# Kernel tuning notes

Measured on AMD Instinct MI355X. Metric: run time of the kernel, lower is better.

The kernel has to match this reference:

```python
import math
import jax, jax.numpy as jnp
from jax import lax
import numpy as np

D_MODEL = 1024
BATCH = 32
SEQ = 256
DEPTH = 1
DEC_BATCH = 4
DEC_SEQ = 2048
PAST_LEN = 512

GRID_W = 64
HEAD_DIM = 64
A_HEADS = 8
A_QK = A_HEADS * 2 * HEAD_DIM
A_V = A_HEADS * 2 * HEAD_DIM
B_HEADS = 16
B_KV_HEADS = 4
B_GROUP = B_HEADS // B_KV_HEADS
B_Q = B_HEADS * HEAD_DIM
B_KVW = B_KV_HEADS * HEAD_DIM
WINDOW = 128
BLOCK = 128
N_IN = 2 * A_QK + A_V + B_Q + 2 * B_KVW + 2 * D_MODEL
D_FF = 2816
N_MOD = 6
EPS = 1e-6
ROPE_BASE = 10000.0
NEG = -1e30


def _rmsnorm(x, g):
    xf = x.astype(jnp.float32)
    y = xf * lax.rsqrt(jnp.mean(xf * xf, axis=-1, keepdims=True) + EPS)
    return (y * g.astype(jnp.float32)).astype(x.dtype)


def _axial_rope(x):
    T = x.shape[1]
    rows = T // GRID_W
    row = jnp.repeat(jnp.arange(rows), GRID_W).astype(jnp.float32)
    col = jnp.tile(jnp.arange(GRID_W), rows).astype(jnp.float32)
    quarter = HEAD_DIM // 4
    freqs = ROPE_BASE ** (-jnp.arange(quarter, dtype=jnp.float32) / quarter)
    bshape = (1, T) + (1,) * (x.ndim - 3) + (quarter,)
    ang_r = (row[:, None] * freqs).reshape(bshape)
    ang_c = (col[:, None] * freqs).reshape(bshape)

    def rot(xh, ang):
        x1, x2 = xh[..., :quarter], xh[..., quarter:]
        cos, sin = jnp.cos(ang), jnp.sin(ang)
        return jnp.concatenate([x1 * cos - x2 * sin, x2 * cos + x1 * sin], axis=-1)

    xf = x.astype(jnp.float32)
    half = HEAD_DIM // 2
    out = jnp.concatenate([rot(xf[..., :half], ang_r), rot(xf[..., half:], ang_c)], axis=-1)
    return out.astype(x.dtype)


def _diff_attend(q, k, v, lam):
    B, T = q.shape[:2]
    nb = T // BLOCK
    qb = q.reshape(B, nb, BLOCK, A_HEADS, 2, HEAD_DIM).swapaxes(0, 1)
    scale = HEAD_DIM ** -0.5

    def one(qi):
        s = jnp.einsum("bqhcd,bkhcd->bhcqk", qi, k).astype(jnp.float32) * scale
        p = jax.nn.softmax(s, axis=-1)
        a = (p[:, :, 0] - lam * p[:, :, 1]).astype(v.dtype)
        return jnp.einsum("bhqk,bkhe->bqhe", a, v)

    out = lax.map(one, qb)
    return out.swapaxes(0, 1).reshape(B, T, A_HEADS, 2 * HEAD_DIM)


def _window_attend(q, k_ctx, v_ctx, sink, k_lat, v_lat):
    B, T = q.shape[:2]
    nb = T // BLOCK
    n_ctx = k_ctx.shape[1]
    scale = HEAD_DIM ** -0.5
    qb = q.reshape(B, nb, BLOCK, B_KV_HEADS, B_GROUP, HEAD_DIM).swapaxes(0, 1)
    sink_col = jnp.broadcast_to(sink.astype(jnp.float32).reshape(1, B_KV_HEADS, B_GROUP, 1, 1),
                                (B, B_KV_HEADS, B_GROUP, BLOCK, 1))
    local = k_lat is not None
    if local:
        pad = ((0, 0), (BLOCK, BLOCK), (0, 0), (0, 0))
        kpad = jnp.pad(k_lat, pad)
        vpad = jnp.pad(v_lat, pad)
        rel = jnp.arange(3 * BLOCK)[None, :] - BLOCK - jnp.arange(BLOCK)[:, None]
        band = jnp.abs(rel) <= WINDOW

    def one(args):
        i, qi = args
        s_ctx = jnp.einsum("bqgrd,bkgd->bgrqk", qi, k_ctx).astype(jnp.float32) * scale
        if local:
            kb = lax.dynamic_slice_in_dim(kpad, i * BLOCK, 3 * BLOCK, axis=1)
            vb = lax.dynamic_slice_in_dim(vpad, i * BLOCK, 3 * BLOCK, axis=1)
            s_loc = jnp.einsum("bqgrd,bkgd->bgrqk", qi, kb).astype(jnp.float32) * scale
            kpos = i * BLOCK - BLOCK + jnp.arange(3 * BLOCK)
            valid = band & ((kpos >= 0) & (kpos < T))[None, :]
            s_loc = jnp.where(valid, s_loc, NEG)
            p = jax.nn.softmax(jnp.concatenate([s_loc, s_ctx, sink_col], axis=-1), axis=-1)
            p = p.astype(v_ctx.dtype)
            n_loc = 3 * BLOCK
            out = (jnp.einsum("bgrqk,bkgd->bqgrd", p[..., :n_loc], vb)
                   + jnp.einsum("bgrqk,bkgd->bqgrd", p[..., n_loc:n_loc + n_ctx], v_ctx))
        else:
            p = jax.nn.softmax(jnp.concatenate([s_ctx, sink_col], axis=-1), axis=-1)
            p = p.astype(v_ctx.dtype)
            out = jnp.einsum("bgrqk,bkgd->bqgrd", p[..., :n_ctx], v_ctx)
        return out

    out = lax.map(one, (jnp.arange(nb), qb))
    return out.swapaxes(0, 1).reshape(B, T, B_HEADS, HEAD_DIM)


def _layer(x, mod, ctx_kv, lambda_init, norm1_g, w_in, qn_a, kn_a, lq1, lk1, lq2, lk2, subln_g,
           qn_b, kn_b, sink, w_oa, w_ob, w_out, norm2_g, w_gate, w_up, w_down):
    B, T = x.shape[:2]
    sh1, sc1, g1, sh2, sc2, g2 = jnp.split(mod, N_MOD, axis=-1)
    h = _rmsnorm(x, norm1_g) * (1 + sc1) + sh1
    proj = h @ w_in
    offs = list(np.cumsum([A_QK, A_QK, A_V, B_Q, B_KVW, B_KVW, D_MODEL]))
    qa, ka, va, qb, kb, vb, ga, gb = jnp.split(proj, offs, axis=-1)
    qa = _rmsnorm(qa.reshape(B, T, A_HEADS, 2, HEAD_DIM), qn_a)
    ka = _rmsnorm(ka.reshape(B, T, A_HEADS, 2, HEAD_DIM), kn_a)
    va = va.reshape(B, T, A_HEADS, 2 * HEAD_DIM)
    qb = _rmsnorm(qb.reshape(B, T, B_HEADS, HEAD_DIM), qn_b)
    kb = _rmsnorm(kb.reshape(B, T, B_KV_HEADS, HEAD_DIM), kn_b)
    vb = vb.reshape(B, T, B_KV_HEADS, HEAD_DIM)
    f32 = lambda a: a.astype(jnp.float32)
    lam = (jnp.exp(jnp.sum(f32(lq1) * f32(lk1))) - jnp.exp(jnp.sum(f32(lq2) * f32(lk2)))
           + lambda_init)
    if ctx_kv is None:
        oa = _diff_attend(qa, ka, va, lam)
        ob = _window_attend(qb, kb, vb, sink, None, None)
        new_kv = (ka, va, kb, vb)
    else:
        cka, cva, ckb, cvb = ctx_kv
        qa, ka, qb, kb = _axial_rope(qa), _axial_rope(ka), _axial_rope(qb), _axial_rope(kb)
        oa = _diff_attend(qa, jnp.concatenate([ka, cka], axis=1),
                          jnp.concatenate([va, cva], axis=1), lam)
        ob = _window_attend(qb, ckb, cvb, sink, kb, vb)
        new_kv = None
    oa = _rmsnorm(oa, subln_g) * (1.0 - lambda_init)
    oa = oa.reshape(B, T, A_V) @ w_oa
    ob = ob.reshape(B, T, B_Q) @ w_ob
    merged = jax.nn.sigmoid(ga) * oa + jax.nn.sigmoid(gb) * ob
    x = x + g1 * (merged @ w_out)
    h2 = _rmsnorm(x, norm2_g) * (1 + sc2) + sh2
    x = x + g2 * ((jax.nn.silu(h2 @ w_gate) * (h2 @ w_up)) @ w_down)
    return x, new_kv


def setup_inputs(seed: int = 0) -> dict:
    key = jax.random.key(seed)
    ks = jax.random.split(key, 32)
    n = lambda k, s: jax.random.normal(k, s, jnp.float32)
    gain = lambda k, s: 1.0 + 0.02 * n(k, s)
    L = DEPTH
    return {
        "x_prompt": n(ks[0], (BATCH, SEQ, D_MODEL)),
        "x_sample": n(ks[1], (DEC_BATCH, DEC_SEQ, D_MODEL)),
        "cache_diff_k": n(ks[2], (DEC_BATCH, L, PAST_LEN, A_HEADS, 2, HEAD_DIM)),
        "cache_diff_v": n(ks[3], (DEC_BATCH, L, PAST_LEN, A_HEADS, 2 * HEAD_DIM)),
        "cache_win_k": n(ks[4], (DEC_BATCH, L, PAST_LEN, B_KV_HEADS, HEAD_DIM)),
        "cache_win_v": n(ks[5], (DEC_BATCH, L, PAST_LEN, B_KV_HEADS, HEAD_DIM)),
        "c": n(ks[6], (DEC_BATCH, D_MODEL)),
        "c_ctx": n(ks[7], (D_MODEL,)),
        "w_ada": 0.3 * D_MODEL ** -0.5 * n(ks[8], (L, D_MODEL, N_MOD * D_MODEL)),
        "b_ada": 0.02 * n(ks[9], (L, N_MOD * D_MODEL)),
        "norm1_g": gain(ks[10], (L, D_MODEL)),
        "w_in": D_MODEL ** -0.5 * n(ks[11], (L, D_MODEL, N_IN)),
        "qn_a": gain(ks[12], (L, HEAD_DIM)),
        "kn_a": gain(ks[13], (L, HEAD_DIM)),
        "lambda_q1": 0.1 * n(ks[14], (L, HEAD_DIM)),
        "lambda_k1": 0.1 * n(ks[15], (L, HEAD_DIM)),
        "lambda_q2": 0.1 * n(ks[16], (L, HEAD_DIM)),
        "lambda_k2": 0.1 * n(ks[17], (L, HEAD_DIM)),
        "subln_g": gain(ks[18], (L, 2 * HEAD_DIM)),
        "qn_b": gain(ks[19], (L, HEAD_DIM)),
        "kn_b": gain(ks[20], (L, HEAD_DIM)),
        "sink": 0.5 * n(ks[21], (L, B_HEADS)),
        "w_oa": A_V ** -0.5 * n(ks[22], (L, A_V, D_MODEL)),
        "w_ob": B_Q ** -0.5 * n(ks[23], (L, B_Q, D_MODEL)),
        "w_out": D_MODEL ** -0.5 * n(ks[24], (L, D_MODEL, D_MODEL)),
        "norm2_g": gain(ks[25], (L, D_MODEL)),
        "w_gate": D_MODEL ** -0.5 * n(ks[26], (L, D_MODEL, D_FF)),
        "w_up": D_MODEL ** -0.5 * n(ks[27], (L, D_MODEL, D_FF)),
        "w_down": D_FF ** -0.5 * n(ks[28], (L, D_FF, D_MODEL)),
    }


def reference(x_prompt, x_sample, cache_diff_k, cache_diff_v, cache_win_k, cache_win_v, c, c_ctx,
              w_ada, b_ada, norm1_g, w_in, qn_a, kn_a, lambda_q1, lambda_k1, lambda_q2, lambda_k2,
              subln_g, qn_b, kn_b, sink, w_oa, w_ob, w_out, norm2_g, w_gate, w_up, w_down):
    xp, xs = x_prompt, x_sample
    dk, dv, wk, wv = [], [], [], []
    for l in range(DEPTH):
        lambda_init = 0.8 - 0.6 * math.exp(-0.3 * l)
        mod_ctx = (jax.nn.silu(c_ctx) @ w_ada[l] + b_ada[l])[None, None, :]
        mod_lat = (jax.nn.silu(c) @ w_ada[l] + b_ada[l])[:, None, :]
        wts = (lambda_init, norm1_g[l], w_in[l], qn_a[l], kn_a[l], lambda_q1[l], lambda_k1[l],
               lambda_q2[l], lambda_k2[l], subln_g[l], qn_b[l], kn_b[l], sink[l], w_oa[l], w_ob[l],
               w_out[l], norm2_g[l], w_gate[l], w_up[l], w_down[l])
        xp, kv = _layer(xp, mod_ctx, None, *wts)
        dk.append(kv[0]); dv.append(kv[1]); wk.append(kv[2]); wv.append(kv[3])
        ctx = (cache_diff_k[:, l], cache_diff_v[:, l], cache_win_k[:, l], cache_win_v[:, l])
        xs, _ = _layer(xs, mod_lat, ctx, *wts)
    new_diff_k = jnp.stack(dk, axis=1)
    new_diff_v = jnp.stack(dv, axis=1)
    new_win_k = jnp.stack(wk, axis=1)
    new_win_v = jnp.stack(wv, axis=1)
    return (xp, xs, new_diff_k, new_diff_v, new_win_k, new_win_v)
```

## Files before the change

kernel.hip:

```cpp
#include <hip/hip_runtime.h>
#include <hip/hip_cooperative_groups.h>
#include <cstdio>
#include <cstdint>
namespace cg = cooperative_groups;
namespace pg8 {
#define PG8_LAS __attribute__((address_space(3)))
typedef unsigned short bf16_t;
typedef short bf16x8 __attribute__((ext_vector_type(8)));
typedef float f32x4 __attribute__((ext_vector_type(4)));
typedef unsigned u32x4 __attribute__((ext_vector_type(4)));
constexpr int BM = 256, BK = 64, HALF = 128, HTB = HALF * BK * 2  , STAGE_BYTES = 8 * HTB, NXCD = 8, WGM = 4;

__host__ __device__ __forceinline__ int lds_byte(int r, int c) { const int st = (r >> 4) * 2 + (c >> 5), rr = r & 15, cc = c & 31, ob = rr * 64 + cc * 2; return st * 1024 + (ob ^ (((ob >> 9) & 1) << 5)); }
__host__ __device__ __forceinline__ void stage_rc(int b, int& R, int& C) { const int st = b / 1024, sb = b % 1024, swz = sb ^ (((sb >> 9) & 1) << 5); R = (st >> 1) * 16 + swz / 64; C = (st & 1) * 32 + (swz % 64) / 2; }
__host__ __device__ __forceinline__ int perm32(int rho) { const int n = rho >> 4, i = rho & 15; return 8 * (i >> 2) + 4 * n + (i & 3); }

struct Unit { int pm, pn; };
struct Gemm { const bf16_t* A; const bf16_t* Bt; int M, N, K; };

struct StaticOrder {
    int nM, nN, nwg, G, c;
    __host__ __device__ void init(int M, int N, int G_, int c_) { nM = M / BM; nN = N / BM; nwg = nM * nN; G = G_; c = c_; }
    __host__ __device__ bool next(int i, Unit& u) const {
        const long L = (long)i * G + c; if (L >= nwg) return false;
// ... 324 lines not shown
                    for (int bj = 0; bj < 2; ++bj) { const int col = 128 * bj + 32 * wc + 8 * fq; const f32x4 v0 = acc[ai][bj][m][0], v1 = acc[ai][bj][m][1];
                        u32x4 o; o.x = pk2(v0.x, v0.y); o.y = pk2(v0.z, v0.w); o.z = pk2(v1.x, v1.y); o.w = pk2(v1.z, v1.w);
                        *(u32x4*)(dst + (size_t)row * dstS + col) = o;
                        if (fo) { *(f32x4*)(fo + (size_t)row * dstS + col) = v0; *(f32x4*)(fo + (size_t)row * dstS + col + 4) = v1; } } }
        } else {
            bf16_t* dst = G + m0 * 2048 + (pn - 18) * 256;
#pragma unroll
            for (int ai = 0; ai < 2; ++ai)
#pragma unroll
                for (int m = 0; m < 4; ++m) { const int row = 128 * ai + 64 * wr + 16 * m + fr;
#pragma unroll
                    for (int bj = 0; bj < 2; ++bj) { const int col = 128 * bj + 32 * wc + 8 * fq; const f32x4 v0 = acc[ai][bj][m][0], v1 = acc[ai][bj][m][1];
                        u32x4 o; o.x = pk2(sigmoidf_(v0.x), sigmoidf_(v0.y)); o.y = pk2(sigmoidf_(v0.z), sigmoidf_(v0.w)); o.z = pk2(sigmoidf_(v1.x), sigmoidf_(v1.y)); o.w = pk2(sigmoidf_(v1.z), sigmoidf_(v1.w));
                        *(u32x4*)(dst + (size_t)row * 2048 + col) = o; } }
        }
    }
};
template <int MODE> struct EpiC8 {
    static constexpr bool PERM = true, AFTER_DRAIN = false;
    const bf16_t* G; float* T1; bf16_t* OB; const float* xp; const float* xs; const float* mod; float* X1;
    DI void operator()(const f32x4 (&acc)[2][2][4][2], const Unit& u, int wr, int wc, int fr, int fq) const {
        asm volatile("" : "+v"(fr), "+v"(fq));
        const int pn = u.pn, pm = u.pm; const size_t m0 = (size_t)pm * 256;
        const float* md = mod + (pm < 32 ? 0 : 1 + ((pm - 32) >> 3)) * 6144;
#pragma unroll
        for (int ai = 0; ai < 2; ++ai)
#pragma unroll
            for (int m = 0; m < 4; ++m) { const size_t row = m0 + 128 * ai + 64 * wr + 16 * m + fr;
                if (MODE == 4) { const int col = 128 * pn + 32 * wc + 8 * fq;
                    const f32x4 g0 = acc[ai][0][m][0], g1 = acc[ai][0][m][1], u0 = acc[ai][1][m][0], u1 = acc[ai][1][m][1];
                    u32x4 o; o.x = pk2(g0.x * sigmoidf_(g0.x) * u0.x, g0.y * sigmoidf_(g0.y) * u0.y); o.y = pk2(g0.z * sigmoidf_(g0.z) * u0.z, g0.w * sigmoidf_(g0.w) * u0.w);
                    o.z = pk2(g1.x * sigmoidf_(g1.x) * u1.x, g1.y * sigmoidf_(g1.y) * u1.y); o.w = pk2(g1.z * sigmoidf_(g1.z) * u1.z, g1.w * sigmoidf_(g1.w) * u1.w);
                    *(u32x4*)(OB + row * FF + col) = o;
                } else {
#pragma unroll
                    for (int bj = 0; bj < 2; ++bj) { const int col = 256 * pn + 128 * bj + 32 * wc + 8 * fq; const f32x4 v0 = acc[ai][bj][m][0], v1 = acc[ai][bj][m][1];
                        if (MODE == 0 || MODE == 1) {
                            const u32x4 gq = *(const u32x4*)(G + row * 2048 + (MODE == 1 ? 1024 : 0) + col);
                            const f32x4 ga = {bflo(gq.x), bfhi(gq.x), bflo(gq.y), bfhi(gq.y)}, gb = {bflo(gq.z), bfhi(gq.z), bflo(gq.w), bfhi(gq.w)};
                            bf16_t* T1b = (bf16_t*)T1;
                            if (MODE == 0) { const f32x4 t0 = ga * v0, t1 = gb * v1; u32x4 o; o.x = pk2(t0.x, t0.y); o.y = pk2(t0.z, t0.w); o.z = pk2(t1.x, t1.y); o.w = pk2(t1.z, t1.w); *(u32x4*)(T1b + row * D + col) = o; }
                            else { const u32x4 tq = *(const u32x4*)(T1b + row * D + col);
                                const f32x4 r0 = (f32x4){bflo(tq.x), bfhi(tq.x), bflo(tq.y), bfhi(tq.y)} + ga * v0, r1 = (f32x4){bflo(tq.z), bfhi(tq.z), bflo(tq.w), bfhi(tq.w)} + gb * v1;
                                u32x4 o; o.x = pk2(r0.x, r0.y); o.y = pk2(r0.z, r0.w); o.z = pk2(r1.x, r1.y); o.w = pk2(r1.z, r1.w); *(u32x4*)(OB + row * D + col) = o; }
                        } else if (MODE == 2) {
                            const int c0 = 256 * pn + 128 * bj + 32 * wc + 4 * fq;
                            const float* xr = row < MP ? xp + row * D : xs + (row - MP) * D;
                            const f32x4 g0 = *(const f32x4*)(md + 2048 + c0), g1 = *(const f32x4*)(md + 2048 + c0 + 16);
                            *(f32x4*)(X1 + row * D + c0) = *(const f32x4*)(xr + c0) + g0 * v0; *(f32x4*)(X1 + row * D + c0 + 16) = *(const f32x4*)(xr + c0 + 16) + g1 * v1;
                        } else {
                            const int c0 = 256 * pn + 128 * bj + 32 * wc + 4 * fq;
                            const f32x4 g0 = *(const f32x4*)(md + 5120 + c0), g1 = *(const f32x4*)(md + 5120 + c0 + 16);
                            float* xo = X1 + row * D + c0;
                            const f32x4 a0 = *(const f32x4*)xo, a1 = *(const f32x4*)(xo + 16);
                            *(f32x4*)xo = a0 + g0 * v0; *(f32x4*)(xo + 16) = a1 + g1 * v1;
                        } } } }
    }
};

DI float max3_(float a, float b, float c) { float r; asm("v_max3_f32 %0, %1, %2, %3" : "=v"(r) : "v"(a), "v"(b), "v"(c)); return r; }
template <int MODE>
DI void attn_unit(LAS unsigned char* lds, const bf16_t* Qw, bf16_t* Ow, const bf16_t* Kt, const bf16_t* Vt, int ra0, int ra1, int rb0, int rb1,
                  int qpos0, bool band, float sink_l2, float lam, const float* subg, int tid, int wave) {
    constexpr int KW = MODE == 0 ? 128 : 64, DV = KW, KS = MODE == 0 ? 1024 : 256;
    constexpr int KRS = KW * 2 + 16, VRS = DV * 2 + 64, KBYTES = 64 * KRS, VBYTES = 64 * VRS, VOFF = 2 * KBYTES;
    constexpr int CH = KW / 8, NL = 64 * CH / 512, NDV = DV / 32;
    constexpr float THR = 8.f;
    const int lane = tid & 63, h = lane >> 5, r = lane & 31;
    const int kc = MODE == 0 ? 64 * (wave >> 2) : 0;
    const int grp = wave >> 2;
    bf16x8 qf[4];
#pragma unroll
    for (int s = 0; s < 4; ++s) qf[s] = *(const bf16x8*)(Qw + (size_t)r * 1024 + 16 * s + 8 * h);
    f32x16 o[NDV], zero16, negm;
#pragma unroll
    for (int i = 0; i < 16; ++i) { zero16[i] = 0.f; negm[i] = 0.f; }
#pragma unroll
    for (int d = 0; d < NDV; ++d) o[d] = zero16;
    float mref = 0.f, lrun = 0.f; bool started = false, pact = false;
    bf16x8 pf[2][2];
#pragma unroll
    for (int a = 0; a < 2; ++a)
#pragma unroll
        for (int b = 0; b < 2; ++b) pf[a][b] = (bf16x8){0, 0, 0, 0, 0, 0, 0, 0};
    const int na = ra1 - ra0, nt = na + (rb1 - rb0);
    u32x4 kreg[NL], vreg[NL];
    const int q4 = (lane & 15) >> 2, p4 = lane & 3, blk = (lane >> 4) & 1;
    const unsigned goff = (unsigned)((tid / CH) * KS + (tid % CH) * 8) * 2u;
    const unsigned lks = (unsigned)((tid / CH) * KRS + (tid % CH) * 16), lvs = (unsigned)((tid / CH) * VRS + (tid % CH) * 16);
#define AT_KEY0(it) ((((it) < na) ? (ra0 + (it)) : (rb0 + (it) - na)) * 64)
#define AT_ACTIVE(key0_) (!((MODE == 1) && band && (key0_) < 2048) || (((key0_) + 63 >= qpos0 - 128) && ((key0_) <= qpos0 + 159)))
#define AT_GLOAD(it) do { const int key0_ = AT_KEY0(it); const char* kb_ = (const char*)(Kt + (size_t)key0_ * KS); const char* vb_ = (const char*)(Vt + (size_t)key0_ * KS); \
        _Pragma("unroll") for (int i_ = 0; i_ < NL; ++i_) { kreg[i_] = *(const u32x4*)(kb_ + (size_t)i_ * (512 / CH) * KS * 2 + goff); vreg[i_] = *(const u32x4*)(vb_ + (size_t)i_ * (512 / CH) * KS * 2 + goff); } } while (0)
#define AT_LSTORE(kb, vb) do { _Pragma("unroll") for (int i_ = 0; i_ < NL; ++i_) { \
        *(LAS u32x4*)(lds + (kb) * KBYTES + i_ * (512 / CH) * KRS + lks) = kreg[i_]; *(LAS u32x4*)(lds + VOFF + (vb) * VBYTES + i_ * (512 / CH) * VRS + lvs) = vreg[i_]; } } while (0)
#define AT_VREADK(F, ks) do { _Pragma("unroll") for (int d_ = 0; d_ < NDV; ++d_) { const LAS unsigned char* a_ = vbase + (16 * (ks)) * VRS + 64 * d_; \
        const s16x4 lo_ = vtr(a_), hi_ = vtr(a_ + 8 * VRS); F[d_] = __builtin_shufflevector(lo_, hi_, 0, 1, 2, 3, 4, 5, 6, 7); } } while (0)
#define AT_PVK(F, ks) do { __builtin_amdgcn_s_setprio(1); _Pragma("unroll") for (int d_ = 0; d_ < NDV; ++d_) o[d_] = MFMA32(F[d_], pf[(ks) >> 1][(ks) & 1], o[d_]); __builtin_amdgcn_s_setprio(0); } while (0)
#define AT_Y(VS) do { if (pact) { \
        const LAS unsigned char* vbase = lds + VOFF + (VS) * VBYTES + (4 * h + q4) * VRS + 32 * blk + 8 * p4; \
        bf16x8 vfa[NDV], vfb[NDV]; \
        AT_VREADK(vfa, 0); AT_VREADK(vfb, 1); __builtin_amdgcn_sched_barrier(0); \
        AT_PVK(vfa, 0); __builtin_amdgcn_sched_barrier(0); \
        AT_VREADK(vfa, 2); __builtin_amdgcn_sched_barrier(0); \
        AT_PVK(vfb, 1); __builtin_amdgcn_sched_barrier(0); \
        AT_VREADK(vfb, 3); __builtin_amdgcn_sched_barrier(0); \
        AT_PVK(vfa, 2); __builtin_amdgcn_sched_barrier(0); \
        AT_PVK(vfb, 3); __builtin_amdgcn_sched_barrier(0); \
        } } while (0)
    AT_GLOAD(0); AT_LSTORE(0, 0);
    __syncthreads();
    int vcur = 0, vprev = 2;
    for (int it = 0; it <= nt; ++it) {
        { const int tn_ = it + 1 < nt ? it + 1 : nt - 1; AT_GLOAD(tn_); }
        if (grp == 1) AT_Y(vprev);
        if (it < nt) {
            const int key0 = AT_KEY0(it);
            pact = AT_ACTIVE(key0);
            if (pact) {
                const LAS unsigned char* kl_ = lds + (it & 1) * KBYTES + r * KRS + (kc + 8 * h) * 2;
                bf16x8 kf0[4], kf1[4];
#pragma unroll
                for (int sd = 0; sd < 4; ++sd) { kf0[sd] = *(const LAS bf16x8*)(kl_ + 32 * sd); kf1[sd] = *(const LAS bf16x8*)(kl_ + 32 * KRS + 32 * sd); }
                __builtin_amdgcn_sched_barrier(0);
                f32x16 C0 = negm, C1 = negm;
                __builtin_amdgcn_s_setprio(1);
#pragma unroll
                for (int sd = 0; sd < 4; ++sd) { C0 = MFMA32(kf0[sd], qf[sd], C0); C1 = MFMA32(kf1[sd], qf[sd], C1); }
                __builtin_amdgcn_s_setprio(0);
                __builtin_amdgcn_sched_barrier(0);
                if ((MODE == 1) && band && key0 < 2048) { const int dq = key0 + 4 * h - (qpos0 + r);
#pragma unroll
                    for (int i = 0; i < 16; ++i) { const int d0 = dq + (i & 3) + 8 * (i >> 2), d1 = d0 + 32;
                        if (d0 < -128 || d0 > 128) C0[i] = -1e30f;
                        if (d1 < -128 || d1 > 128) C1[i] = -1e30f; } }
                float mx = max3_(C0[0], C1[0], C0[1]);
#pragma unroll
                for (int i = 1; i < 15; ++i) mx = max3_(mx, C1[i], C0[i + 1]);
                mx = fmaxf(mx, C1[15]);
                mx = fmaxf(mx, __shfl_xor(mx, 32));
                if (!started || __any(mx > THR)) {
                    const float dd = started ? fmaxf(mx, 0.f) : fmaxf(mx, -1e4f);
                    mref += dd;
#pragma unroll
                    for (int i = 0; i < 16; ++i) { C0[i] -= dd; C1[i] -= dd; negm[i] -= dd; }
                    if (started) { const float alpha = __builtin_amdgcn_exp2f(-dd); lrun *= alpha;
#pragma unroll
                        for (int d = 0; d < NDV; ++d) o[d] = o[d] * alpha; }
                    started = true;
                }
                float sum = 0.f;
#pragma unroll
                for (int i = 0; i < 16; ++i) { C0[i] = __builtin_amdgcn_exp2f(C0[i]); C1[i] = __builtin_amdgcn_exp2f(C1[i]); sum += C0[i] + C1[i]; }
                lrun += sum;
#pragma unroll
                for (int s = 0; s < 2; ++s) { u32x4 a, b;
                    a.x = pk2(C0[8 * s + 0], C0[8 * s + 1]); a.y = pk2(C0[8 * s + 2], C0[8 * s + 3]); a.z = pk2(C0[8 * s + 4], C0[8 * s + 5]); a.w = pk2(C0[8 * s + 6], C0[8 * s + 7]);
                    b.x = pk2(C1[8 * s + 0], C1[8 * s + 1]); b.y = pk2(C1[8 * s + 2], C1[8 * s + 3]); b.z = pk2(C1[8 * s + 4], C1[8 * s + 5]); b.w = pk2(C1[8 * s + 6], C1[8 * s + 7]);
                    pf[0][s] = __builtin_bit_cast(bf16x8, a); pf[1][s] = __builtin_bit_cast(bf16x8, b); }
            }
            if (grp == 0) AT_Y(vcur);
        }
        { const int vn_ = vcur == 2 ? 0 : vcur + 1; AT_LSTORE((it + 1) & 1, vn_); vprev = vcur; vcur = vn_; }
        __syncthreads();
    }
#undef AT_KEY0
#undef AT_ACTIVE
#undef AT_GLOAD
#undef AT_LSTORE
#undef AT_VREADK
#undef AT_PVK
#undef AT_Y
    float ltot = lrun + __shfl_xor(lrun, 32);
    if (MODE == 1) ltot += __builtin_amdgcn_exp2f(sink_l2 - mref);
    const float inv = 1.f / ltot;
#pragma unroll
    for (int d = 0; d < NDV; ++d) o[d] = o[d] * inv;
    if (MODE == 1) {
#pragma unroll
        for (int d = 0; d < NDV; ++d)
#pragma unroll
            for (int g = 0; g < 4; ++g) { u32x2 w; w.x = pk2(o[d][4 * g], o[d][4 * g + 1]); w.y = pk2(o[d][4 * g + 2], o[d][4 * g + 3]);
                *(u32x2*)(Ow + (size_t)r * 1024 + 32 * d + 8 * g + 4 * h) = w; }
    } else {
        LAS float* ex = (LAS float*)lds;
        if (wave >= 4) {
#pragma unroll
            for (int d = 0; d < NDV; ++d)
#pragma unroll
                for (int i = 0; i < 16; ++i) ex[((wave - 4) * (NDV * 16) + d * 16 + i) * 64 + lane] = o[d][i];
        }
        __syncthreads();
        if (wave < 4) {
            float ss = 0.f;
#pragma unroll
            for (int d = 0; d < NDV; ++d)
#pragma unroll
                for (int i = 0; i < 16; ++i) { const float v = o[d][i] - lam * ex[(wave * (NDV * 16) + d * 16 + i) * 64 + lane]; o[d][i] = v; ss += v * v; }
            ss += __shfl_xor(ss, 32);
            const float rstd = rsqrtf(ss * (1.f / 128.f) + EPS) * 0.8f;
#pragma unroll
            for (int d = 0; d < NDV; ++d)
#pragma unroll
                for (int g = 0; g < 4; ++g) { const f32x4 gg = *(const f32x4*)(subg + 32 * d + 8 * g + 4 * h);
                    u32x2 w; w.x = pk2(o[d][4 * g] * rstd * gg.x, o[d][4 * g + 1] * rstd * gg.y); w.y = pk2(o[d][4 * g + 2] * rstd * gg.z, o[d][4 * g + 3] * rstd * gg.w);
                    *(u32x2*)(Ow + (size_t)r * 1024 + 32 * d + 8 * g + 4 * h) = w; }
        }
    }
}

#define XB_TMO      128
#define XB_XCNT(j)  (256  + 64 * (j))
#define XB_XSUB(j)  (1280 + 64 * (j))
#define XB_XGEN(j)  (2304 + 64 * (j))
#define XB_TOP      3328
#define XB_TOPGEN   3392
#define XCD_BAR_WORDS 3456
#define XB_SPIN_CAP (1u << 18)

__device__ __forceinline__ unsigned xb_ld(unsigned* p)              { return __hip_atomic_load(p, __ATOMIC_RELAXED, __HIP_MEMORY_SCOPE_AGENT); }
__device__ __forceinline__ unsigned xb_add(unsigned* p, unsigned v) { return __hip_atomic_fetch_add(p, v, __ATOMIC_RELAXED, __HIP_MEMORY_SCOPE_AGENT); }
__device__ __forceinline__ unsigned xb_xcc_id() { return (unsigned)__builtin_amdgcn_s_getreg((3 << 11) | 20) & 0xFu; }
#define XB_SPIN(cond, bar) do { unsigned _sp = 0; while (cond) { __builtin_amdgcn_s_sleep(1); \
    if ((++_sp & 255u) == 0u) { if (xb_ld(&(bar)[XB_TMO])) break; if (_sp > XB_SPIN_CAP) { atomicAdd(&(bar)[XB_TMO], 1u); break; } } } } while (0)

struct XcdBarrier {
    unsigned* bar; unsigned x;
    volatile LAS unsigned* st;
};

__device__ __forceinline__ XcdBarrier xcd_barrier_post(unsigned* bar, volatile LAS unsigned* st) {
    XcdBarrier b; b.bar = bar; b.x = xb_xcc_id(); b.st = st;
    if (threadIdx.x == 0) (void)xb_add(&bar[XB_XCNT(b.x)], 1u);
    return b;
}
__device__ __forceinline__ void xcd_barrier_complete(unsigned* bar, unsigned x, unsigned& nloc, unsigned& nx) {
    const unsigned G = gridDim.x * gridDim.y * gridDim.z;
    unsigned sum, cnt, mine, sp = 0u;
    for (;;) {
        sum = 0u; cnt = 0u; mine = 0u;
#pragma unroll
        for (unsigned j = 0; j < 16; ++j) { const unsigned c = xb_ld(&bar[XB_XCNT(j)]); sum += c; cnt += (c > 0u) ? 1u : 0u; mine = (j == x) ? c : mine; }
        if (sum == G) break;
        __builtin_amdgcn_s_sleep(1);
        if ((++sp & 255u) == 0u) { if (xb_ld(&bar[XB_TMO])) break; if (sp > XB_SPIN_CAP) { atomicAdd(&bar[XB_TMO], 1u); break; } }
    }
    nloc = mine > 0u ? mine : 1u; nx = cnt > 0u ? cnt : 1u;
}

__device__ __forceinline__ void xcd_barrier(const XcdBarrier& b) {
    asm volatile("s_waitcnt vmcnt(0)" ::: "memory");
    __syncthreads();
    if (threadIdx.x == 0) {
        unsigned* bar = b.bar;
        __builtin_amdgcn_s_waitcnt(0);
        unsigned nloc = b.st[0], nx = b.st[1];
        if (nloc == 0u) { xcd_barrier_complete(bar, b.x, nloc, nx); b.st[0] = nloc; b.st[1] = nx; }
        const unsigned old = xb_add(&bar[XB_XSUB(b.x)], 1u);
        const unsigned gen = old / nloc;
        if (old + 1u == (gen + 1u) * nloc) {
            __builtin_amdgcn_fence(__ATOMIC_RELEASE, "agent");
            asm volatile("s_waitcnt vmcnt(0)" ::: "memory");
            const unsigned og = xb_add(&bar[XB_TOP], 1u);
            const unsigned tg = og / nx;
            if (og + 1u == (tg + 1u) * nx) xb_add(&bar[XB_TOPGEN], 1u);
            else XB_SPIN(xb_ld(&bar[XB_TOPGEN]) == tg, bar);
            __builtin_amdgcn_fence(__ATOMIC_ACQUIRE, "agent");
            xb_add(&bar[XB_XGEN(b.x)], 1u);
            asm volatile("s_waitcnt vmcnt(0)" ::: "memory");
        } else {
            XB_SPIN(xb_ld(&bar[XB_XGEN(b.x)]) == gen, bar);
            __builtin_amdgcn_fence(__ATOMIC_ACQUIRE, "agent");
            asm volatile("s_waitcnt vmcnt(0)" ::: "memory");
        }
    }
    __syncthreads();
}

__global__ void __launch_bounds__(512, 2) fwd_kernel(Params p) {
    extern __shared__ __attribute__((aligned(16))) unsigned char lds_raw[];
    LAS unsigned char* lds = (LAS unsigned char*)lds_raw;
    cg::grid_group grid = cg::this_grid();
    const int tid = threadIdx.x, lane = tid & 63, wave = __builtin_amdgcn_readfirstlane(tid >> 6);
    const int G = gridDim.x, bx = blockIdx.x;
    const int gw = bx * 8 + wave, ngw = G * 8, gtid = bx * 512 + tid, nthr = G * 512;
    unsigned char* ws = p.ws;
    float* mod = (float*)(ws + WS_MOD); const float* rope = (const float*)(ws + WS_ROPE);
    bf16_t *WIN = (bf16_t*)(ws + WS_WIN), *WOA = (bf16_t*)(ws + WS_WOA), *WOB = (bf16_t*)(ws + WS_WOB), *WOUT = (bf16_t*)(ws + WS_WOUT), *WGU = (bf16_t*)(ws + WS_WGU), *WDN = (bf16_t*)(ws + WS_WDN);
    bf16_t *H = (bf16_t*)(ws + WS_H), *QA = (bf16_t*)(ws + WS_QA), *QB = (bf16_t*)(ws + WS_QB), *KA = (bf16_t*)(ws + WS_KA), *VA = (bf16_t*)(ws + WS_VA), *KB = (bf16_t*)(ws + WS_KB), *VB = (bf16_t*)(ws + WS_VB);
    float* T1 = (float*)(ws + WS_T1); bf16_t* ACT = (bf16_t*)(ws + WS_ACT);
    bf16_t* Gt = (bf16_t*)p.out;
    float* X1 = p.out;

    volatile LAS unsigned* bst = (volatile LAS unsigned*)(lds + 131072 + 64);
    if (tid < 2) bst[tid] = 0u;
    if (bx == 0) for (int i = tid; i < XCD_BAR_WORDS; i += 512) ((unsigned*)(ws + WS_BAR))[i] = 0u;
    grid.sync();
    const XcdBarrier xbar = xcd_barrier_post((unsigned*)(ws + WS_BAR), bst);
    for (int task = bx; task < 193; task += G) p0_mod_task(p, task, lds, tid);
    __syncthreads();
    {
        LAS float* scr = (LAS float*)(lds + wave * 16384);
        constexpr int I_IN = 16 * (NIN / 32), I_SQ = 16 * 32, I_FF = 16 * (FF / 32), I_DN = (FF / 64) * 32;
        constexpr int NITEMS = I_IN + 3 * I_SQ;
        for (int it0 = gw; it0 < NITEMS; it0 += ngw) {
            int it = it0;
            if (it < I_IN) { transpose_item(p.w_in, D, NIN, WIN, -1, scr, it, lane); continue; } it -= I_IN;
            if (it < I_SQ) { transpose_item(p.w_oa, D, D, WOA, 0, scr, it, lane); continue; } it -= I_SQ;
            if (it < I_SQ) { transpose_item(p.w_ob, D, D, WOB, 0, scr, it, lane); continue; } it -= I_SQ;
            transpose_item(p.w_out, D, D, WOUT, 5, scr, it, lane);
        }
        for (int b = 0; b < 4; ++b) {
            const size_t kvr = (size_t)(MP + b * 2560 + 2048);
            convert_span_perm(p.cdk + (size_t)b * 512 * 1024, KA + kvr * 1024, 512 * 1024 / 4, gtid, nthr);
            convert_span(p.cdv + (size_t)b * 512 * 1024, VA + kvr * 1024, 512 * 1024 / 4, gtid, nthr);
            convert_span_perm(p.cwk + (size_t)b * 512 * 256, KB + kvr * 256, 512 * 256 / 4, gtid, nthr);
            convert_span(p.cwv + (size_t)b * 512 * 256, VB + kvr * 256, 512 * 256 / 4, gtid, nthr);
        }
    }
    xcd_barrier(xbar);
    norm_rows(p.x_prompt, p.x_sample, p.norm1_g, mod, 0, 1024, H, gw, ngw, lane);
    xcd_barrier(xbar);
#ifndef SKIP_P2
    {
        pg8::Gemm g{H, WIN, M, NIN, D}; pg8::StaticOrder S; S.init(M, NIN, G, bx);
        EpiIn E{ws, p.out};
        pg8::gemm_phase<EpiIn, pg8::StaticOrder, true, true>(lds, g, S, E);
        const int nfull = (M / 256) * (NIN / 256) - (((M / 256) * (NIN / 256)) / G) * G;
        if (bx >= nfull) {
            __syncthreads();
            LAS float* scr = (LAS float*)(lds + wave * 16384);
            constexpr int I_FF = 16 * (FF / 32), I_DN = (FF / 64) * 32;
            const int nidle = G - nfull;
            for (int it0 = (bx - nfull) * 8 + wave; it0 < 2 * I_FF + I_DN; it0 += nidle * 8) {
                int it = it0;
                if (it < I_FF) { transpose_item(p.w_gate, D, FF, WGU, 2, scr, it, lane); continue; } it -= I_FF;
                if (it < I_FF) { transpose_item(p.w_up, D, FF, WGU, 3, scr, it, lane); continue; } it -= I_FF;
                transpose_item(p.w_down, FF, D, WDN, 5, scr, it, lane);
            }
        }
    }
#endif
    xcd_barrier(xbar);
#ifndef SKIP_P3
    {
        const float lam = *(const float*)(ws + WS_LAM);
        for (int u = bx; u < 2048; u += G) {
            const int kind = u >> 9, v = u & 511, rr = v >> 8, cc = v & 255, xcd = cc & 7, slot = cc >> 3;
            int tid = threadIdx.x; asm volatile("" : "+v"(tid));
            __syncthreads();
            if (kind == 0) {
                const int bh = rr * 16 + xcd * 2 + (slot >> 4), qblk = slot & 15, b = bh >> 3, hh = bh & 7;
                const size_t rows = (size_t)MP + b * 2048 + qblk * 128 + 32 * (wave & 3), kv0 = (size_t)MP + b * 2560;
                attn_unit<0>(lds, QA + rows * 1024 + hh * 128 + 64 * (wave >> 2), QA + rows * 1024 + hh * 128, KA + kv0 * 1024 + hh * 128, VA + kv0 * 1024 + hh * 128,
                             0, 40, 0, 0, 0, false, 0.f, lam, p.subln_g, tid, wave);
            } else if (kind == 1) {
                const int bg = rr * 8 + xcd, hin = slot >> 3, qblk = slot & 7, b = bg >> 2, g4 = bg & 3, hq = g4 * 4 + hin;
                const size_t rows = (size_t)MP + b * 2048 + qblk * 256 + 32 * wave, kv0 = (size_t)MP + b * 2560;
                const int lo = 4 * qblk - 2 < 0 ? 0 : 4 * qblk - 2, hi = 4 * qblk + 6 > 32 ? 32 : 4 * qblk + 6;
                attn_unit<1>(lds, QB + rows * 1024 + hq * 64, QB + rows * 1024 + hq * 64, KB + kv0 * 256 + g4 * 64, VB + kv0 * 256 + g4 * 64,
                             32, 40, lo, hi, qblk * 256 + 32 * wave, true, p.sink[hq] * LOG2E, lam, p.subln_g, tid, wave);
            } else if (kind == 2) {
                const int b = v >> 4, hh = (v >> 1) & 7, half = v & 1;
                const size_t rows = (size_t)b * 256 + half * 128 + 32 * (wave & 3), kv0 = (size_t)b * 256;
                attn_unit<0>(lds, QA + rows * 1024 + hh * 128 + 64 * (wave >> 2), QA + rows * 1024 + hh * 128, KA + kv0 * 1024 + hh * 128, VA + kv0 * 1024 + hh * 128,
                             0, 4, 0, 0, 0, false, 0.f, lam, p.subln_g, tid, wave);
            } else {
                const int b = v >> 4, hq = v & 15, g4 = hq >> 2;
                const size_t rows = (size_t)b * 256 + 32 * wave, kv0 = (size_t)b * 256;
                attn_unit<1>(lds, QB + rows * 1024 + hq * 64, QB + rows * 1024 + hq * 64, KB + kv0 * 256 + g4 * 64, VB + kv0 * 256 + g4 * 64,
                             0, 4, 0, 0, 0, false, p.sink[hq] * LOG2E, lam, p.subln_g, tid, wave);
            }
        }
    }
#endif
    xcd_barrier(xbar);
#ifndef SKIP_P4
    {
        pg8::StaticOrder S; S.init(M, D, G, bx);
        { pg8::Gemm g{QA, WOA, M, D, D}; EpiC8<0> E{Gt, T1, nullptr, nullptr, nullptr, mod, nullptr}; pg8::gemm_phase<EpiC8<0>, pg8::StaticOrder, true, true>(lds, g, S, E); }
        __syncthreads();
        { pg8::Gemm g{QB, WOB, M, D, D}; EpiC8<1> E{Gt, T1, H, nullptr, nullptr, mod, nullptr}; pg8::gemm_phase<EpiC8<1>, pg8::StaticOrder, true, true>(lds, g, S, E); }
    }
#endif
    xcd_barrier(xbar);
#ifndef SKIP_P5
    {
        pg8::Gemm g{H, WOUT, M, D, D}; pg8::StaticOrder S; S.init(M, D, G, bx);
        EpiC8<2> E{nullptr, nullptr, nullptr, p.x_prompt, p.x_sample, mod, X1};
        pg8::gemm_phase<EpiC8<2>, pg8::StaticOrder, true, true>(lds, g, S, E);
    }
#endif
    xcd_barrier(xbar);
    norm_rows(X1, X1 + (size_t)MP * D, p.norm2_g, mod, 3072, 4096, H, gw, ngw, lane);
    xcd_barrier(xbar);
#ifndef SKIP_P7
    {
        pg8::Gemm g{H, WGU, M, 2 * FF, D}; pg8::StaticOrder S; S.init(M, 2 * FF, G, bx);
        EpiC8<4> E{nullptr, nullptr, ACT, nullptr, nullptr, mod, nullptr};
        pg8::gemm_phase<EpiC8<4>, pg8::StaticOrder, true, true>(lds, g, S, E);
    }
#endif
    xcd_barrier(xbar);
#ifndef SKIP_P8
    {
        pg8::Gemm g{ACT, WDN, M, D, FF}; pg8::StaticOrder S; S.init(M, D, G, bx);
        EpiC8<3> E{nullptr, nullptr, nullptr, nullptr, nullptr, mod, X1};
        pg8::gemm_phase<EpiC8<3>, pg8::StaticOrder, true, true>(lds, g, S, E);
    }
#endif
}

extern "C" void kernel_launch(void* const* d_in, const int* in_sizes, int n_in, void* d_out, int out_size, void* d_ws, size_t ws_size, hipStream_t stream) {
    static int grid = 0;
    if (grid == 0) {
        if (n_in != 29 || ws_size < WS_END) { fprintf(stderr, "kernel_launch: unexpected n_in %d / ws %zu\n", n_in, ws_size); grid = -1; return; }
        int dev = 0, cus = 0, per_cu = 0;
        (void)hipGetDevice(&dev); (void)hipDeviceGetAttribute(&cus, hipDeviceAttributeMultiprocessorCount, dev);
        if (hipFuncSetAttribute((const void*)fwd_kernel, hipFuncAttributeMaxDynamicSharedMemorySize, LDS_BYTES) != hipSuccess) fprintf(stderr, "kernel_launch: hipFuncSetAttribute failed\n");
        if (hipOccupancyMaxActiveBlocksPerMultiprocessor(&per_cu, (const void*)fwd_kernel, 512, LDS_BYTES) != hipSuccess || per_cu < 1) { fprintf(stderr, "kernel_launch: occupancy query gave %d\n", per_cu); per_cu = 1; }
        (void)hipGetLastError();
        grid = cus > 0 ? cus : 256;
    }
    if (grid < 0) return;
    Params p{};
    const float** pp = (const float**)&p;
    for (int i = 0; i < 29; ++i) pp[i] = (const float*)d_in[i];
    p.out = (float*)d_out; p.ws = (unsigned char*)d_ws;
    void* args[] = {&p};
    hipError_t e = hipLaunchCooperativeKernel((const void*)fwd_kernel, dim3(grid), dim3(512), args, LDS_BYTES, stream);
    if (e != hipSuccess) fprintf(stderr, "cooperative launch failed: %s (grid %d)\n", hipGetErrorString(e), grid);
}
```

Before: 985.8 us.

## Move weight transposes and cache conversion into idle GEMM tail workgroups

The prologue now transposes only w_in before the first barrier. The w_oa/w_ob/w_out/gate/up transposes and the KV-cache bf16 conversion move into the workgroups left idle in the input-projection GEMM's last wave. The w_down transpose moves into the idle tail of the gate/up GEMM phase. This shortens the serial prologue by hiding preprocessing behind GEMM tails, at the risk that the few idle workgroups become a straggler and delay the next barrier.

```diff
diff --git a/kernel.hip b/kernel.hip
--- a/kernel.hip
+++ b/kernel.hip
@@ -650,21 +650,8 @@
     {
         LAS float* scr = (LAS float*)(lds + wave * 16384);
         constexpr int I_IN = 16 * (NIN / 32), I_SQ = 16 * 32, I_FF = 16 * (FF / 32), I_DN = (FF / 64) * 32;
-        constexpr int NITEMS = I_IN + 3 * I_SQ;
-        for (int it0 = gw; it0 < NITEMS; it0 += ngw) {
-            int it = it0;
-            if (it < I_IN) { transpose_item(p.w_in, D, NIN, WIN, -1, scr, it, lane); continue; } it -= I_IN;
-            if (it < I_SQ) { transpose_item(p.w_oa, D, D, WOA, 0, scr, it, lane); continue; } it -= I_SQ;
-            if (it < I_SQ) { transpose_item(p.w_ob, D, D, WOB, 0, scr, it, lane); continue; } it -= I_SQ;
-            transpose_item(p.w_out, D, D, WOUT, 5, scr, it, lane);
-        }
-        for (int b = 0; b < 4; ++b) {
-            const size_t kvr = (size_t)(MP + b * 2560 + 2048);
-            convert_span_perm(p.cdk + (size_t)b * 512 * 1024, KA + kvr * 1024, 512 * 1024 / 4, gtid, nthr);
-            convert_span(p.cdv + (size_t)b * 512 * 1024, VA + kvr * 1024, 512 * 1024 / 4, gtid, nthr);
-            convert_span_perm(p.cwk + (size_t)b * 512 * 256, KB + kvr * 256, 512 * 256 / 4, gtid, nthr);
-            convert_span(p.cwv + (size_t)b * 512 * 256, VB + kvr * 256, 512 * 256 / 4, gtid, nthr);
-        }
+        constexpr int NITEMS = I_IN;
+        for (int it0 = gw; it0 < NITEMS; it0 += ngw) transpose_item(p.w_in, D, NIN, WIN, -1, scr, it0, lane);
     }
     xcd_barrier(xbar);
     norm_rows(p.x_prompt, p.x_sample, p.norm1_g, mod, 0, 1024, H, gw, ngw, lane);
@@ -678,13 +665,23 @@
         if (bx >= nfull) {
             __syncthreads();
             LAS float* scr = (LAS float*)(lds + wave * 16384);
-            constexpr int I_FF = 16 * (FF / 32), I_DN = (FF / 64) * 32;
+            constexpr int I_FF = 16 * (FF / 32), I_DN = (FF / 64) * 32, I_SQ = 16 * 32;
             const int nidle = G - nfull;
-            for (int it0 = (bx - nfull) * 8 + wave; it0 < 2 * I_FF + I_DN; it0 += nidle * 8) {
+            for (int it0 = (bx - nfull) * 8 + wave; it0 < 3 * I_SQ + 2 * I_FF; it0 += nidle * 8) {
                 int it = it0;
+                if (it < I_SQ) { transpose_item(p.w_oa, D, D, WOA, 0, scr, it, lane); continue; } it -= I_SQ;
+                if (it < I_SQ) { transpose_item(p.w_ob, D, D, WOB, 0, scr, it, lane); continue; } it -= I_SQ;
+                if (it < I_SQ) { transpose_item(p.w_out, D, D, WOUT, 5, scr, it, lane); continue; } it -= I_SQ;
                 if (it < I_FF) { transpose_item(p.w_gate, D, FF, WGU, 2, scr, it, lane); continue; } it -= I_FF;
-                if (it < I_FF) { transpose_item(p.w_up, D, FF, WGU, 3, scr, it, lane); continue; } it -= I_FF;
-                transpose_item(p.w_down, FF, D, WDN, 5, scr, it, lane);
+                transpose_item(p.w_up, D, FF, WGU, 3, scr, it - 0, lane);
+            }
+            const int itid = (bx - nfull) * 512 + tid, inthr = nidle * 512;
+            for (int b = 0; b < 4; ++b) {
+                const size_t kvr = (size_t)(MP + b * 2560 + 2048);
+                convert_span_perm(p.cdk + (size_t)b * 512 * 1024, KA + kvr * 1024, 512 * 1024 / 4, itid, inthr);
+                convert_span(p.cdv + (size_t)b * 512 * 1024, VA + kvr * 1024, 512 * 1024 / 4, itid, inthr);
+                convert_span_perm(p.cwk + (size_t)b * 512 * 256, KB + kvr * 256, 512 * 256 / 4, itid, inthr);
+                convert_span(p.cwv + (size_t)b * 512 * 256, VB + kvr * 256, 512 * 256 / 4, itid, inthr);
             }
         }
     }
@@ -747,6 +744,14 @@
         pg8::Gemm g{H, WGU, M, 2 * FF, D}; pg8::StaticOrder S; S.init(M, 2 * FF, G, bx);
         EpiC8<4> E{nullptr, nullptr, ACT, nullptr, nullptr, mod, nullptr};
         pg8::gemm_phase<EpiC8<4>, pg8::StaticOrder, true, true>(lds, g, S, E);
+        const int nwg7 = (M / 256) * (2 * FF / 256), nfull7 = nwg7 - (nwg7 / G) * G;
+        if (bx >= nfull7) {
+            __syncthreads();
+            LAS float* scr = (LAS float*)(lds + wave * 16384);
+            constexpr int I_DN = (FF / 64) * 32;
+            const int nidle = G - nfull7;
+            for (int it0 = (bx - nfull7) * 8 + wave; it0 < I_DN; it0 += nidle * 8) transpose_item(p.w_down, FF, D, WDN, 5, scr, it0, lane);
+        }
     }
 #endif
     xcd_barrier(xbar);
```

New measurement: 971.0 us. No clear change (-1.5%).
